# Kernel optimization log

Hardware: AMD Instinct MI355X
Metric: run time of the kernel (lower is better)

The kernel has to match this reference:

```python
import math
import jax, jax.numpy as jnp
from jax import lax


D_MODEL = 1024
BATCH = 8
SEQ = 2048
DEPTH = 1
DEC_BATCH = 128
DEC_SEQ = 4
PAST_LEN = 16384

D_SSM = D_MODEL
SSM_HEAD_DIM = 64
SSM_HEADS = D_SSM // SSM_HEAD_DIM
SSM_GROUPS = 2
SSM_STATE = 128
SSM_CONV = 4
SSM_CHUNK = 128
D_XBC = D_SSM + 2 * SSM_GROUPS * SSM_STATE
D_POOL = D_MODEL
POOL_WINDOWS = (2, 4, 8, 16)
POOL_GROUPS = len(POOL_WINDOWS)
POOL_GROUP_DIM = D_POOL // POOL_GROUPS
POOL_HIST = max(POOL_WINDOWS) - 1
D_MIX = D_SSM + D_POOL
D_IN_PROJ = D_SSM + D_XBC + SSM_HEADS + D_POOL
N_MEM = 256
MEM_HEADS = 4
MEM_HEAD_DIM = D_MODEL // MEM_HEADS
D_FF = 2816
FFN_CONV = 3
EPS = 1e-6


def rmsnorm(x, g):
    xf = x.astype(jnp.float32)
    y = xf * lax.rsqrt(jnp.mean(xf * xf, axis=-1, keepdims=True) + EPS)
    return (y * g.astype(jnp.float32)).astype(x.dtype)


def gated_group_rmsnorm(y, z, g):
    shp = y.shape
    t = (y * jax.nn.silu(z)).astype(jnp.float32).reshape(shp[:-1] + (SSM_GROUPS, shp[-1] // SSM_GROUPS))
    t = t * lax.rsqrt(jnp.mean(t * t, axis=-1, keepdims=True) + EPS)
    return (t.reshape(shp) * g.astype(jnp.float32)).astype(y.dtype)


def causal_dwconv(prev, x, w, b):
    width = w.shape[0]
    seqlen = x.shape[1]
    ext = jnp.concatenate([prev, x], axis=1)
    y = b + sum(ext[:, k:k + seqlen] * w[k] for k in range(width))
    return y, ext[:, ext.shape[1] - (width - 1):]


def ssd_chunked(x, dt, a, b_in, c_in, h0):
    bsz, seqlen, n_heads, hd = x.shape
    n_groups, n_state = b_in.shape[2], b_in.shape[3]
    rep = n_heads // n_groups
    q = min(SSM_CHUNK, seqlen)
    nc = -(-seqlen // q)
    pad = nc * q - seqlen
    f32 = jnp.float32

    def chunked(t):
        t = jnp.pad(t.astype(f32), [(0, 0), (0, pad)] + [(0, 0)] * (t.ndim - 2))
        return t.reshape((bsz, nc, q) + t.shape[2:])

    xdt = chunked(x * dt[..., None]).reshape(bsz, nc, q, n_groups, rep, hd)
    da = chunked(dt * a).reshape(bsz, nc, q, n_groups, rep)
    bc = chunked(b_in)
    cc = chunked(c_in)
    acs = jnp.cumsum(da, axis=2)
    seg = acs[:, :, :, None] - acs[:, :, None, :]
    causal = jnp.tril(jnp.ones((q, q), dtype=bool))[None, None, :, :, None, None]
    decay = jnp.where(causal, jnp.exp(jnp.where(causal, seg, 0.0)), 0.0)
    cb = jnp.einsum('bclgn,bcsgn->bclsg', cc, bc)
    y_diag = jnp.einsum('bclsg,bclsgr,bcsgrp->bclgrp', cb, decay, xdt)
    decay_end = jnp.exp(acs[:, :, -1:] - acs)
    chunk_states = jnp.einsum('bcsgn,bcsgr,bcsgrp->bcgrpn', bc, decay_end, xdt)
    chunk_decay = jnp.exp(acs[:, :, -1])

    def step(h, inp):
        s, dcy = inp
        return h * dcy[..., None, None] + s, h

    h_init = h0.astype(f32).reshape(bsz, n_groups, rep, hd, n_state)
    h_final, h_prev = lax.scan(step, h_init, (jnp.moveaxis(chunk_states, 1, 0), jnp.moveaxis(chunk_decay, 1, 0)))
    h_prev = jnp.moveaxis(h_prev, 0, 1)
    y_off = jnp.einsum('bclgn,bcgrpn,bclgr->bclgrp', cc, h_prev, jnp.exp(acs))
    y = (y_diag + y_off).reshape(bsz, nc * q, n_heads, hd)[:, :seqlen]
    return y.astype(x.dtype), h_final.reshape(bsz, n_heads, hd, n_state).astype(h0.dtype)


def multiscale_pool(prev, v, start):
    seqlen = v.shape[1]
    ext = jnp.concatenate([prev, v], axis=1)
    cs = jnp.pad(jnp.cumsum(ext.astype(jnp.float32), axis=1), [(0, 0), (1, 0), (0, 0)])
    pos = start + jnp.arange(seqlen)
    e = POOL_HIST + 1
    outs = []
    for gi, w in enumerate(POOL_WINDOWS):
        lo, hi = gi * POOL_GROUP_DIM, (gi + 1) * POOL_GROUP_DIM
        win = cs[:, e:e + seqlen, lo:hi] - cs[:, e - w:e - w + seqlen, lo:hi]
        cnt = jnp.minimum(pos + 1, w).astype(jnp.float32)[None, :, None]
        outs.append(win / cnt)
    pooled = jnp.concatenate(outs, axis=-1) - v.astype(jnp.float32)
    return pooled.astype(v.dtype), ext[:, ext.shape[1] - POOL_HIST:]


def memory_kv(mem, norm_memkv, w_mk, w_mv):
    bsz = mem.shape[0]
    hm = rmsnorm(mem, norm_memkv)
    k = (hm @ w_mk).reshape(bsz, N_MEM, MEM_HEADS, MEM_HEAD_DIM)
    v = (hm @ w_mv).reshape(bsz, N_MEM, MEM_HEADS, MEM_HEAD_DIM)
    return k, v


def hybrid_layer(x, mem_k, mem_v, ssm_h, conv_buf, pool_buf, ffn_buf, start,
                 norm_mix, w_in, ssm_conv_w, ssm_conv_b, ssm_dt_bias, ssm_a_log, ssm_d, ssm_norm,
                 w_pool, pool_scale, w_out, norm_mem, w_mq, w_mo,
                 norm_ffn, w_up, ffn_conv_w, ffn_conv_b, w_down):
    bsz, seqlen, _ = x.shape
    f32 = jnp.float32
    h = rmsnorm(x, norm_mix)
    proj = h @ w_in
    z, xbc, dt_raw, v_pool = jnp.split(proj, [D_SSM, D_SSM + D_XBC, D_SSM + D_XBC + SSM_HEADS], axis=-1)
    xbc, conv_new = causal_dwconv(conv_buf, xbc, ssm_conv_w, ssm_conv_b)
    xbc = jax.nn.silu(xbc)
    xs, b_ssm, c_ssm = jnp.split(xbc, [D_SSM, D_SSM + SSM_GROUPS * SSM_STATE], axis=-1)
    xs = xs.reshape(bsz, seqlen, SSM_HEADS, SSM_HEAD_DIM)
    dt = jax.nn.softplus((dt_raw + ssm_dt_bias).astype(f32))
    a = -jnp.exp(ssm_a_log.astype(f32))
    y, ssm_new = ssd_chunked(xs, dt, a,
                             b_ssm.reshape(bsz, seqlen, SSM_GROUPS, SSM_STATE),
                             c_ssm.reshape(bsz, seqlen, SSM_GROUPS, SSM_STATE), ssm_h)
    y = y + xs * ssm_d[:, None]
    y = gated_group_rmsnorm(y.reshape(bsz, seqlen, D_SSM), z, ssm_norm)
    pooled, pool_new = multiscale_pool(pool_buf, v_pool, start)
    pooled = jnp.einsum('blgc,gcd->blgd', pooled.reshape(bsz, seqlen, POOL_GROUPS, POOL_GROUP_DIM), w_pool)
    pooled = pooled.reshape(bsz, seqlen, D_POOL) * pool_scale
    x = x + jnp.concatenate([y, pooled], axis=-1) @ w_out
    h = rmsnorm(x, norm_mem)
    qm = (h @ w_mq).reshape(bsz, seqlen, MEM_HEADS, MEM_HEAD_DIM)
    s = jnp.einsum('blhd,bmhd->bhlm', qm, mem_k).astype(f32) * (MEM_HEAD_DIM ** -0.5)
    pr = jax.nn.softmax(s, axis=-1).astype(x.dtype)
    o = jnp.einsum('bhlm,bmhd->blhd', pr, mem_v).reshape(bsz, seqlen, D_MODEL)
    x = x + o @ w_mo
    h = rmsnorm(x, norm_ffn)
    u = h @ w_up
    u, ffn_new = causal_dwconv(ffn_buf, u, ffn_conv_w, ffn_conv_b)
    g, val = jnp.split(u, [D_FF], axis=-1)
    x = x + (jax.nn.silu(g) * val) @ w_down
    return x, ssm_new, conv_new, pool_new, ffn_new


def setup_inputs(seed: int = 0) -> dict:
    key = jax.random.key(seed)
    ks = iter(jax.random.split(key, 48))
    f32 = jnp.float32

    def nrm(shape, scale):
        return jax.random.normal(next(ks), shape, f32) * scale

    def gain(shape):
        return 1.0 + nrm(shape, 0.02)

    dt0 = jnp.exp(jax.random.uniform(next(ks), (DEPTH, SSM_HEADS), f32)
                  * (math.log(0.1) - math.log(0.001)) + math.log(0.001))
    dt_bias = dt0 + jnp.log(-jnp.expm1(-dt0))
    a_log = jnp.log(jax.random.uniform(next(ks), (DEPTH, SSM_HEADS), f32, 1.0, 16.0))
    return {
        'x_prompt': nrm((BATCH, SEQ, D_MODEL), 1.0),
        'x_sample': nrm((DEC_BATCH, DEC_SEQ, D_MODEL), 1.0),
        'mem_prompt': nrm((BATCH, N_MEM, D_MODEL), 1.0),
        'state_ssm': nrm((DEPTH, DEC_BATCH, SSM_HEADS, SSM_HEAD_DIM, SSM_STATE), 0.1),
        'state_ssm_conv': nrm((DEPTH, DEC_BATCH, SSM_CONV - 1, D_XBC), 1.0),
        'state_pool': nrm((DEPTH, DEC_BATCH, POOL_HIST, D_POOL), 1.0),
        'state_ffn_conv': nrm((DEPTH, DEC_BATCH, FFN_CONV - 1, 2 * D_FF), 1.0),
        'cache_mem_k': nrm((DEPTH, DEC_BATCH, N_MEM, MEM_HEADS, MEM_HEAD_DIM), 1.0),
        'cache_mem_v': nrm((DEPTH, DEC_BATCH, N_MEM, MEM_HEADS, MEM_HEAD_DIM), 1.0),
        'norm_mix': gain((DEPTH, D_MODEL)),
        'w_in': nrm((DEPTH, D_MODEL, D_IN_PROJ), D_MODEL ** -0.5),
        'ssm_conv_w': nrm((DEPTH, SSM_CONV, D_XBC), 0.5),
        'ssm_conv_b': nrm((DEPTH, D_XBC), 0.02),
        'ssm_dt_bias': dt_bias,
        'ssm_a_log': a_log,
        'ssm_d': 1.0 + nrm((DEPTH, SSM_HEADS), 0.1),
        'ssm_norm': gain((DEPTH, D_SSM)),
        'w_pool': nrm((DEPTH, POOL_GROUPS, POOL_GROUP_DIM, POOL_GROUP_DIM), POOL_GROUP_DIM ** -0.5),
        'pool_scale': 1.0 + nrm((DEPTH, D_POOL), 0.1),
        'w_out': nrm((DEPTH, D_MIX, D_MODEL), D_MIX ** -0.5),
        'norm_mem': gain((DEPTH, D_MODEL)),
        'norm_memkv': gain((DEPTH, D_MODEL)),
        'w_mq': nrm((DEPTH, D_MODEL, D_MODEL), D_MODEL ** -0.5),
        'w_mk': nrm((DEPTH, D_MODEL, D_MODEL), D_MODEL ** -0.5),
        'w_mv': nrm((DEPTH, D_MODEL, D_MODEL), D_MODEL ** -0.5),
        'w_mo': nrm((DEPTH, D_MODEL, D_MODEL), D_MODEL ** -0.5),
        'norm_ffn': gain((DEPTH, D_MODEL)),
        'w_up': nrm((DEPTH, D_MODEL, 2 * D_FF), D_MODEL ** -0.5),
        'ffn_conv_w': nrm((DEPTH, FFN_CONV, 2 * D_FF), 0.5),
        'ffn_conv_b': nrm((DEPTH, 2 * D_FF), 0.02),
        'w_down': nrm((DEPTH, D_FF, D_MODEL), D_FF ** -0.5),
        'final_norm': gain((D_MODEL,)),
    }


def reference(x_prompt, x_sample, mem_prompt, state_ssm, state_ssm_conv, state_pool, state_ffn_conv,
              cache_mem_k, cache_mem_v,
              norm_mix, w_in, ssm_conv_w, ssm_conv_b, ssm_dt_bias, ssm_a_log, ssm_d, ssm_norm,
              w_pool, pool_scale, w_out, norm_mem, norm_memkv, w_mq, w_mk, w_mv, w_mo,
              norm_ffn, w_up, ffn_conv_w, ffn_conv_b, w_down, final_norm):
    layer_params = [norm_mix, w_in, ssm_conv_w, ssm_conv_b, ssm_dt_bias, ssm_a_log, ssm_d, ssm_norm,
                    w_pool, pool_scale, w_out, norm_mem, w_mq, w_mo,
# ... rest of the reference not shown
```

## Files before the change

### kernel.hip

```cpp
#include <hip/hip_runtime.h>
#include <hip/hip_cooperative_groups.h>
#include <cstdio>
namespace cg = cooperative_groups;

typedef unsigned short bf16_t;
typedef short bf16x8 __attribute__((ext_vector_type(8)));
typedef short s16x4 __attribute__((ext_vector_type(4)));
typedef float f32x4 __attribute__((ext_vector_type(4)));
typedef unsigned u32x4 __attribute__((ext_vector_type(4)));
typedef unsigned u32x2 __attribute__((ext_vector_type(2)));
#define LDSB __attribute__((address_space(3)))

constexpr int TP = 16384, TS = 512, TT = TP + TS;
constexpr int NTHR = 512;
constexpr int LDS_BYTES = 139264 + 256;
constexpr float EPS = 1e-6f;
#ifndef PHASE_MASK
#define PHASE_MASK 0xFFFF
#endif
#ifndef REPEAT_MASK
#define REPEAT_MASK 0
#endif
#ifndef PROBE3
#define PROBE3 0
// ... 659 lines not shown
#pragma unroll
                    for (int e = 0; e < 8; ++e) o[(size_t)i * 1024 + e] = prev[(size_t)(i + 4) * 1024 + e]; }
            } else if (tl0 > 0) {
                for (int jj = 1; jj < win; ++jj) { float v[8]; unpack8(ld8(vp + (size_t)(t0 - jj) * 2560), v);
#pragma unroll
                    for (int e = 0; e < 8; ++e) sum[e] += v[e]; }
            }
            u32x4 rp[16];
#pragma unroll
            for (int j = 0; j < 16; ++j) { if (j < len) rp[j] = ld8(vp + (size_t)(t0 + j) * 2560); }
#pragma unroll
            for (int j = 0; j < 16; ++j) {
                if (j >= len) continue;
                float v[8], o8[8]; unpack8(rp[j], v);
                const int tl = tl0 + j;
                const float inv = 1.0f / (float)(samp ? win : (tl + 1 < win ? tl + 1 : win));
#pragma unroll
                for (int e = 0; e < 8; ++e) { sum[e] += v[e]; o8[e] = sum[e] * inv - v[e]; }
                *(u32x4*)((bf16_t*)(ws + W_MIX) + (size_t)(t0 + j) * 2048 + 1024 + c0) = pack8(o8);
                const int to = j - win + 1;
                if (samp) {
                    if (to >= 0) { float q[8]; unpack8(ld8(vp + (size_t)(t0 + to) * 2560), q);
#pragma unroll
                        for (int e = 0; e < 8; ++e) sum[e] -= q[e]; }
                    else {
#pragma unroll
                        for (int e = 0; e < 8; ++e) sum[e] -= prev[(size_t)(15 + to) * 1024 + e]; }
                    float* o = P->out + O_POOLS + (size_t)(bidx * 15 + 11 + j) * 1024 + c0;
#pragma unroll
                    for (int e = 0; e < 8; ++e) o[e] = v[e];
                } else {
                    if (tl0 + to >= 0) { float q[8]; unpack8(ld8(vp + (size_t)(t0 + to) * 2560), q);
#pragma unroll
                        for (int e = 0; e < 8; ++e) sum[e] -= q[e]; }
                    if (tl >= 2033) { float* o = P->out + O_POOLP + (size_t)(bidx * 15 + tl - 2033) * 1024 + c0;
#pragma unroll
                        for (int e = 0; e < 8; ++e) o[e] = v[e]; }
                }
            }
        }
    }
}

constexpr int CS_STR = 136;
constexpr int X_STR = 40;
__device__ __forceinline__ s16x4 tr_read(const bf16_t* p) { return __builtin_bit_cast(s16x4, __builtin_amdgcn_ds_read_tr16_b64_v4i16((LDSB s16x4*)p)); }

#define LDS_BARRIER() asm volatile("s_waitcnt lgkmcnt(0)\n\ts_barrier" ::: "memory")
__device__ __forceinline__ void ssd_prompt(PP P, int item, char* shm, const int tid) {
    const int w = tid >> 6, lane = tid & 63, fr = lane & 15, fq = lane >> 4;
    const int b = item >> 5, hd = (item >> 1) & 15, ph = item & 1, g = hd >> 3;
    const float a = -expf(P->a_log[hd]);
    const float Dh = P->ssm_d[hd];
    char* ws = P->ws;
    const bf16_t* xact = (const bf16_t*)(ws + W_XACT);
    const float* dtb = (const float*)(ws + W_DT);
    bf16_t* ybuf = (bf16_t*)(ws + W_Y);
    bf16_t* Cs = (bf16_t*)(shm);
    bf16_t* Bs = (bf16_t*)(shm + 34816);
    bf16_t* Xd = (bf16_t*)(shm + 69632);
    bf16_t* X2 = (bf16_t*)(shm + 69632 + 10240);
    bf16_t* Ht = (bf16_t*)(shm + 69632 + 20480);
    float* acs = (float*)(shm + 69632 + 30720);
    float* dts = (float*)(shm + 69632 + 31232);
    f32x4 Hacc[2];
    Hacc[0] = (f32x4){0.f, 0.f, 0.f, 0.f}; Hacc[1] = (f32x4){0.f, 0.f, 0.f, 0.f};
    const int q4 = fr >> 2, p4 = fr & 3;
    u32x4 pc[4], pb[4], px; float pd0, pd1;
    const int ls = tid >> 4, ln8 = (tid & 15) * 8;
    const int xs = tid >> 2, xp8 = (tid & 3) * 8;
#define SSD_PREFETCH(cc) do { const int _t0 = b * 2048 + (cc) * 128; \
        _Pragma("unroll") for (int i = 0; i < 4; ++i) { const bf16_t* src = xact + (size_t)(_t0 + ls + i * 32) * 1536 + g * 128 + ln8; pc[i] = *(const u32x4*)(src + 1280); pb[i] = *(const u32x4*)(src + 1024); } \
        px = *(const u32x4*)(xact + (size_t)(_t0 + xs) * 1536 + hd * 64 + ph * 32 + xp8); \
        pd0 = dtb[(size_t)(_t0 + 2 * lane) * 16 + hd]; pd1 = dtb[(size_t)(_t0 + 2 * lane + 1) * 16 + hd]; } while (0)
    SSD_PREFETCH(0);
    for (int c = 0; c < 16; ++c) {
        const int t0 = b * 2048 + c * 128;
        if (w == 0) {
            const float d0 = pd0, d1 = pd1;
            const float s = (d0 + d1) * a; float v = s;
#pragma unroll
            for (int off = 1; off < 64; off <<= 1) { const float t = __shfl_up(v, off); if (lane >= off) v += t; }
            const float excl = v - s;
            acs[2 * lane] = excl + d0 * a; acs[2 * lane + 1] = v; dts[2 * lane] = d0; dts[2 * lane + 1] = d1;
        }
#pragma unroll
        for (int pt = 0; pt < 2; ++pt) { u32x2 o; o.x = pk2(Hacc[pt][0], Hacc[pt][1]); o.y = pk2(Hacc[pt][2], Hacc[pt][3]); *(u32x2*)(Ht + (w * 16 + fr) * X_STR + pt * 16 + fq * 4) = o; }
#pragma unroll
        for (int i = 0; i < 4; ++i) { *(u32x4*)(Cs + (ls + i * 32) * CS_STR + ln8) = pc[i]; *(u32x4*)(Bs + (ls + i * 32) * CS_STR + ln8) = pb[i]; }
        LDS_BARRIER();
        {
            float x[8], xa[8], xb[8]; unpack8(px, x);
            const float dtv = dts[xs], dec = __expf(acs[127] - acs[xs]) * dtv;
#pragma unroll
            for (int e = 0; e < 8; ++e) { xa[e] = x[e] * dtv; xb[e] = x[e] * dec; }
            *(u32x4*)(Xd + xs * X_STR + xp8) = pack8(xa);
            *(u32x4*)(X2 + xs * X_STR + xp8) = pack8(xb);
        }
        if (c < 15) SSD_PREFETCH(c + 1);
        bf16x8 Cf[4];
#pragma unroll
        for (int kk = 0; kk < 4; ++kk) Cf[kk] = *(const bf16x8*)(Cs + (w * 16 + fr) * CS_STR + kk * 32 + fq * 8);
        const int lrow = w * 16 + fr; const float al = acs[lrow];
        bf16x8 Gf[4];
#pragma unroll
        for (int kk = 0; kk < 4; ++kk) {
            u32x2 half[2];
#pragma unroll
            for (int hh = 0; hh < 2; ++hh) {
                const int st = 2 * kk + hh;
                half[hh].x = 0u; half[hh].y = 0u;
                if (st <= w) {
                    f32x4 ga = (f32x4){0.f, 0.f, 0.f, 0.f};
#pragma unroll
                    for (int k2 = 0; k2 < 4; ++k2) { const bf16x8 Bf = *(const bf16x8*)(Bs + (st * 16 + fr) * CS_STR + k2 * 32 + fq * 8); ga = __builtin_amdgcn_mfma_f32_16x16x32_bf16(Bf, Cf[k2], ga, 0, 0, 0); }
                    const int s0 = st * 16 + fq * 4; const f32x4 as4 = *(const f32x4*)(acs + s0);
                    float gv[4];
#pragma unroll
                    for (int j = 0; j < 4; ++j) gv[j] = (s0 + j <= lrow) ? ga[j] * __expf(al - as4[j]) : 0.f;
                    half[hh].x = pk2(gv[0], gv[1]); half[hh].y = pk2(gv[2], gv[3]);
                }
            }
            u32x4 g4; g4.x = half[0].x; g4.y = half[0].y; g4.z = half[1].x; g4.w = half[1].y;
            Gf[kk] = __builtin_bit_cast(bf16x8, g4);
        }
        LDS_BARRIER();
        {
            f32x4 Yd[2], Yo[2];
            Yd[0] = Yd[1] = Yo[0] = Yo[1] = (f32x4){0.f, 0.f, 0.f, 0.f};
            const int nkk = (w >> 1) + 1;
#pragma unroll
            for (int kk = 0; kk < 4; ++kk) {
                if (kk < nkk) {
#pragma unroll
                    for (int pt = 0; pt < 2; ++pt) {
                        const bf16_t* base = Xd + (kk * 32 + fq * 4 + q4) * X_STR + pt * 16 + p4 * 4;
                        bf16x8 Xf; Xf.lo = tr_read(base); Xf.hi = tr_read(base + 16 * X_STR);
                        Yd[pt] = __builtin_amdgcn_mfma_f32_16x16x32_bf16(Xf, Gf[kk], Yd[pt], 0, 0, 0);
                    }
                }
            }
#pragma unroll
            for (int kk = 0; kk < 4; ++kk)
#pragma unroll
                for (int pt = 0; pt < 2; ++pt) {
                    const bf16_t* hbp = Ht + (kk * 32 + fq * 8 + q4) * X_STR + pt * 16 + p4 * 4;
                    bf16x8 Hf; Hf.lo = tr_read(hbp); Hf.hi = tr_read(hbp + 4 * X_STR);
                    Yo[pt] = __builtin_amdgcn_mfma_f32_16x16x32_bf16(Hf, Cf[kk], Yo[pt], 0, 0, 0);
                }
            const float el = __expf(al); const float rdt = Dh / dts[lrow];
#pragma unroll
            for (int pt = 0; pt < 2; ++pt) {
                const u32x2 xr = *(const u32x2*)(Xd + lrow * X_STR + pt * 16 + fq * 4);
                const f32x4 y = Yd[pt] + el * Yo[pt] + rdt * (f32x4){bflo(xr.x), bfhi(xr.x), bflo(xr.y), bfhi(xr.y)};
                u32x2 o; o.x = pk2(y[0], y[1]); o.y = pk2(y[2], y[3]);
                *(u32x2*)(ybuf + (size_t)(t0 + lrow) * 1024 + hd * 64 + ph * 32 + pt * 16 + fq * 4) = o;
            }
        }
        {
            const float dc = __expf(acs[127]);
            Hacc[0] *= dc; Hacc[1] *= dc;
#pragma unroll
            for (int kk = 0; kk < 4; ++kk) {
                const bf16_t* bb = Bs + (kk * 32 + fq * 8 + q4) * CS_STR + w * 16 + p4 * 4;
                bf16x8 Bf; Bf.lo = tr_read(bb); Bf.hi = tr_read(bb + 4 * CS_STR);
#pragma unroll
                for (int pt = 0; pt < 2; ++pt) {
                    const bf16_t* xb = X2 + (kk * 32 + fq * 8 + q4) * X_STR + pt * 16 + p4 * 4;
                    bf16x8 Xf; Xf.lo = tr_read(xb); Xf.hi = tr_read(xb + 4 * X_STR);
                    Hacc[pt] = __builtin_amdgcn_mfma_f32_16x16x32_bf16(Xf, Bf, Hacc[pt], 0, 0, 0);
                }
            }
        }
        LDS_BARRIER();
    }
#undef SSD_PREFETCH
    float* so = P->out + O_SSMP + ((size_t)(b * 16 + hd) * 64 + ph * 32) * 128;
#pragma unroll
    for (int pt = 0; pt < 2; ++pt)
#pragma unroll
        for (int j = 0; j < 4; ++j) so[(size_t)(pt * 16 + fq * 4 + j) * 128 + w * 16 + fr] = Hacc[pt][j];
}

template <int NI>
__device__ __forceinline__ void ssd_sample(PP P, int item0, int istride, const int tid) {
    const int p = tid >> 3, n0 = (tid & 7) * 16;
    char* ws = P->ws;
    const bf16_t* xact = (const bf16_t*)(ws + W_XACT);
    const float* dtb = (const float*)(ws + W_DT);
    bf16_t* ybuf = (bf16_t*)(ws + W_Y);
    f32x4 hs[NI][4]; u32x4 rb[NI][4][2], rc[NI][4][2]; float xv[NI][4], dtv[NI][4];
#pragma unroll
    for (int q = 0; q < NI; ++q) {
        const int item = item0 + q * istride, b = item >> 4, hd = item & 15, g = hd >> 3;
        const size_t sidx = ((size_t)(b * 16 + hd) * 64 + p) * 128 + n0;
#pragma unroll
        for (int i = 0; i < 4; ++i) hs[q][i] = __builtin_nontemporal_load((const f32x4*)(P->state_ssm + sidx + i * 4));
#pragma unroll
        for (int i = 0; i < 4; ++i) {
            const int t = TP + b * 4 + i;
            xv[q][i] = bf2f(xact[(size_t)t * 1536 + hd * 64 + p]);
            dtv[q][i] = dtb[(size_t)t * 16 + hd];
            rb[q][i][0] = ld8(xact + (size_t)t * 1536 + 1024 + g * 128 + n0); rb[q][i][1] = ld8(xact + (size_t)t * 1536 + 1024 + g * 128 + n0 + 8);
            rc[q][i][0] = ld8(xact + (size_t)t * 1536 + 1280 + g * 128 + n0); rc[q][i][1] = ld8(xact + (size_t)t * 1536 + 1280 + g * 128 + n0 + 8);
        }
    }
#pragma unroll
    for (int q = 0; q < NI; ++q) {
        const int item = item0 + q * istride, b = item >> 4, hd = item & 15;
        const float a = -expf(P->a_log[hd]);
        const float Dh = P->ssm_d[hd];
        const size_t sidx = ((size_t)(b * 16 + hd) * 64 + p) * 128 + n0;
        float h[16];
#pragma unroll
        for (int i = 0; i < 4; ++i) { h[i * 4] = hs[q][i][0]; h[i * 4 + 1] = hs[q][i][1]; h[i * 4 + 2] = hs[q][i][2]; h[i * 4 + 3] = hs[q][i][3]; }
#pragma unroll
        for (int i = 0; i < 4; ++i) {
            const int t = TP + b * 4 + i;
            const float dA = __expf(dtv[q][i] * a), dx = dtv[q][i] * xv[q][i];
            float Bv[16], Cv[16];
            { float t8[8]; unpack8(rb[q][i][0], t8);
#pragma unroll
              for (int e = 0; e < 8; ++e) Bv[e] = t8[e];
              unpack8(rb[q][i][1], t8);
#pragma unroll
              for (int e = 0; e < 8; ++e) Bv[8 + e] = t8[e];
              unpack8(rc[q][i][0], t8);
#pragma unroll
              for (int e = 0; e < 8; ++e) Cv[e] = t8[e];
              unpack8(rc[q][i][1], t8);
#pragma unroll
              for (int e = 0; e < 8; ++e) Cv[8 + e] = t8[e]; }
            float part = 0.f;
#pragma unroll
            for (int e = 0; e < 16; ++e) { h[e] = h[e] * dA + dx * Bv[e]; part += h[e] * Cv[e]; }
            part += __shfl_xor(part, 1); part += __shfl_xor(part, 2); part += __shfl_xor(part, 4);
            if ((tid & 7) == 0) ybuf[(size_t)t * 1024 + hd * 64 + p] = f2bf(part + Dh * xv[q][i]);
        }
        float* so = P->out + O_SSMS + sidx;
#pragma unroll
        for (int i = 0; i < 4; ++i) __builtin_nontemporal_store((f32x4){h[i * 4], h[i * 4 + 1], h[i * 4 + 2], h[i * 4 + 3]}, (f32x4*)(so + i * 4));
    }
}

__device__ __forceinline__ void phase_gatednorm(PP P, int gw, int nw, const int tid) {
    const int lane = tid & 63;
    char* ws = P->ws;
    const bf16_t* ybuf = (const bf16_t*)(ws + W_Y); const bf16_t* zbuf = (const bf16_t*)(ws + W_Z);
    bf16_t* mix = (bf16_t*)(ws + W_MIX);
    for (int row0 = gw; row0 < TT; row0 += 4 * nw) {
        u32x2 yv[4][4], zv[4][4];
#pragma unroll
        for (int r = 0; r < 4; ++r) { const int row = row0 + r * nw; if (row < TT) {
#pragma unroll
            for (int j = 0; j < 4; ++j) { yv[r][j] = *(const u32x2*)(ybuf + (size_t)row * 1024 + j * 256 + lane * 4); zv[r][j] = *(const u32x2*)(zbuf + (size_t)row * 1024 + j * 256 + lane * 4); } } }
#pragma unroll
        for (int r = 0; r < 4; ++r) { const int row = row0 + r * nw; if (row < TT) {
            float t[4][4]; float ss0 = 0.f, ss1 = 0.f;
#pragma unroll
            for (int j = 0; j < 4; ++j) {
                const float y0 = bflo(yv[r][j].x), y1 = bfhi(yv[r][j].x), y2 = bflo(yv[r][j].y), y3 = bfhi(yv[r][j].y);
                const float z0 = bflo(zv[r][j].x), z1 = bfhi(zv[r][j].x), z2 = bflo(zv[r][j].y), z3 = bfhi(zv[r][j].y);
                t[j][0] = y0 * silu_f(z0); t[j][1] = y1 * silu_f(z1); t[j][2] = y2 * silu_f(z2); t[j][3] = y3 * silu_f(z3);
                const float q = t[j][0] * t[j][0] + t[j][1] * t[j][1] + t[j][2] * t[j][2] + t[j][3] * t[j][3];
                if (j < 2) ss0 += q; else ss1 += q;
            }
            ss0 = wave_sum(ss0); ss1 = wave_sum(ss1);
            const float r0 = rsqrtf(ss0 * (1.0f / 512.0f) + EPS), r1 = rsqrtf(ss1 * (1.0f / 512.0f) + EPS);
#pragma unroll
            for (int j = 0; j < 4; ++j) {
                const float rr = j < 2 ? r0 : r1;
                const f32x4 g4 = *(const f32x4*)(P->ssm_norm + j * 256 + lane * 4);
                u32x2 o; o.x = pk2(t[j][0] * rr * g4[0], t[j][1] * rr * g4[1]); o.y = pk2(t[j][2] * rr * g4[2], t[j][3] * rr * g4[3]);
                *(u32x2*)(mix + (size_t)row * 2048 + j * 256 + lane * 4) = o;
            }
        } }
    }
}

__device__ __forceinline__ void phase_norm(PP P, const float* gain, bool final_out, int gw, int nw, const int tid) {
    const int lane = tid & 63;
    char* ws = P->ws;
    const bf16_t* hb = (const bf16_t*)(ws + W_H);
    const float* ss3 = (const float*)(ws + W_SS3);
    for (int row0 = gw; row0 < TT; row0 += 4 * nw) {
        u32x2 xv[4][4]; float sq[4];
#pragma unroll
        for (int r = 0; r < 4; ++r) { const int row = row0 + r * nw; if (row < TT) { sq[r] = ss3[row];
#pragma unroll
            for (int j = 0; j < 4; ++j) xv[r][j] = *(const u32x2*)(hb + (size_t)row * 1024 + j * 256 + lane * 4); } }
#pragma unroll
        for (int r = 0; r < 4; ++r) { const int row = row0 + r * nw; if (row < TT) {
            const float rstd = rsqrtf(sq[r] * (1.0f / 1024.0f) + EPS);
#pragma unroll
            for (int j = 0; j < 4; ++j) {
                const f32x4 g4 = *(const f32x4*)(gain + j * 256 + lane * 4);
                const f32x4 x = (f32x4){bflo(xv[r][j].x), bfhi(xv[r][j].x), bflo(xv[r][j].y), bfhi(xv[r][j].y)};
                __builtin_nontemporal_store(x * rstd * g4, (f32x4*)(P->out + O_YP + (size_t)row * 1024 + j * 256 + lane * 4));
            }
        } }
    }
}

__device__ __forceinline__ void attn_sample(PP P, int item, char* shm, const int tid) {
    const int w = tid >> 6, lane = tid & 63, fr = lane & 15, fq = lane >> 4;
    const int b = item >> 2, hh = item & 3;
    char* ws = P->ws;
    const bf16_t* qb = (const bf16_t*)(ws + W_Q);
    float* sc = (float*)shm;
    float* part = (float*)(shm + 4096);
    const float* vp = P->cache_v + ((size_t)(b * 256 + w * 32) * 4 + hh) * 256 + lane * 4;
    f32x4 v0[16], v1[16];
#pragma unroll
    for (int mm = 0; mm < 16; ++mm) v0[mm] = __builtin_nontemporal_load((const f32x4*)(vp + (size_t)mm * 1024));
    bf16x8 qf[8];
#pragma unroll
    for (int kk = 0; kk < 8; ++kk) {
        bf16x8 z = {0, 0, 0, 0, 0, 0, 0, 0};
        if (fr < 4) z = *(const bf16x8*)(qb + (size_t)(TP + b * 4 + fr) * 1024 + hh * 256 + kk * 32 + fq * 8);
        qf[kk] = z;
    }
#pragma unroll
    for (int mt = 0; mt < 2; ++mt) {
        const int key = w * 32 + mt * 16 + fr;
        const float* kp = P->cache_k + ((size_t)(b * 256 + key) * 4 + hh) * 256 + fq * 8;
        f32x4 k0[8], k1[8];
#pragma unroll
        for (int kk = 0; kk < 8; ++kk) { k0[kk] = __builtin_nontemporal_load((const f32x4*)(kp + kk * 32)); k1[kk] = __builtin_nontemporal_load((const f32x4*)(kp + kk * 32 + 4)); }
        f32x4 acc = (f32x4){0.f, 0.f, 0.f, 0.f};
#pragma unroll
        for (int kk = 0; kk < 8; ++kk) {
            u32x4 pk; pk.x = pk2(k0[kk][0], k0[kk][1]); pk.y = pk2(k0[kk][2], k0[kk][3]); pk.z = pk2(k1[kk][0], k1[kk][1]); pk.w = pk2(k1[kk][2], k1[kk][3]);
            acc = __builtin_amdgcn_mfma_f32_16x16x32_bf16(qf[kk], __builtin_bit_cast(bf16x8, pk), acc, 0, 0, 0);
        }
        if (fq == 0) {
#pragma unroll
            for (int j = 0; j < 4; ++j) sc[j * 256 + w * 32 + mt * 16 + fr] = acc[j];
        }
    }
    LDS_BARRIER();
#pragma unroll
    for (int mm = 0; mm < 16; ++mm) v1[mm] = __builtin_nontemporal_load((const f32x4*)(vp + (size_t)(16 + mm) * 1024));
    if (w < 4) {
        f32x4 s = *(const f32x4*)(sc + w * 256 + lane * 4);
        float m = fmaxf(fmaxf(s[0], s[1]), fmaxf(s[2], s[3])); m = wave_max(m);
        s[0] = __expf(s[0] - m); s[1] = __expf(s[1] - m); s[2] = __expf(s[2] - m); s[3] = __expf(s[3] - m);
        float su = (s[0] + s[1]) + (s[2] + s[3]); su = wave_sum(su);
        const float inv = 1.0f / su;
        *(f32x4*)(sc + w * 256 + lane * 4) = s * inv;
    }
    LDS_BARRIER();
    {
        f32x4 o[4];
#pragma unroll
        for (int i = 0; i < 4; ++i) o[i] = (f32x4){0.f, 0.f, 0.f, 0.f};
#pragma unroll
        for (int mm = 0; mm < 16; ++mm) {
#pragma unroll
            for (int i = 0; i < 4; ++i) o[i] += sc[i * 256 + w * 32 + mm] * v0[mm];
        }
#pragma unroll
        for (int mm = 0; mm < 16; ++mm) {
#pragma unroll
            for (int i = 0; i < 4; ++i) o[i] += sc[i * 256 + w * 32 + 16 + mm] * v1[mm];
        }
#pragma unroll
        for (int i = 0; i < 4; ++i) *(f32x4*)(part + (w * 4 + i) * 256 + lane * 4) = o[i];
    }
    LDS_BARRIER();
    {
        const int i = tid >> 7, d2 = (tid & 127) * 2;
        float s0 = 0.f, s1 = 0.f;
#pragma unroll
        for (int ww = 0; ww < 8; ++ww) { s0 += part[(ww * 4 + i) * 256 + d2]; s1 += part[(ww * 4 + i) * 256 + d2 + 1]; }
        *(unsigned*)((bf16_t*)(ws + W_O) + (size_t)(TP + b * 4 + i) * 1024 + hh * 256 + d2) = pk2(s0, s1);
    }
    LDS_BARRIER();
}

__device__ __forceinline__ void phase_ffnconv(PP P, int gtid, int nthreads) {
    char* ws = P->ws;
    const bf16_t* u = (const bf16_t*)(ws + W_U);
    bf16_t* act = (bf16_t*)(ws + W_ACT);
    for (int idx = gtid; idx < 1152 * 352; idx += nthreads) {
        const int run = idx / 352, cg = idx % 352;
        const bool samp = run >= 1024;
        int t0, len, bidx, tl0;
        if (!samp) { t0 = run * 16; len = 16; bidx = t0 >> 11; tl0 = t0 & 2047; } else { bidx = run - 1024; t0 = TP + bidx * 4; len = 4; tl0 = 0; }
        const int cgc = cg * 8, cvc = 2816 + cg * 8;
        float wg0[8], wg1[8], wg2[8], wv0[8], wv1[8], wv2[8], bg[8], bv[8], hg0[8], hg1[8], hv0[8], hv1[8];
#pragma unroll
        for (int e = 0; e < 8; ++e) {
            wg0[e] = P->ffn_w[cgc + e]; wg1[e] = P->ffn_w[5632 + cgc + e]; wg2[e] = P->ffn_w[11264 + cgc + e];
            wv0[e] = P->ffn_w[cvc + e]; wv1[e] = P->ffn_w[5632 + cvc + e]; wv2[e] = P->ffn_w[11264 + cvc + e];
            bg[e] = P->ffn_b[cgc + e]; bv[e] = P->ffn_b[cvc + e];
        }
        if (samp) {
#pragma unroll
            for (int e = 0; e < 8; ++e) {
                hg0[e] = P->state_ffn[(size_t)(bidx * 2 + 0) * 5632 + cgc + e]; hg1[e] = P->state_ffn[(size_t)(bidx * 2 + 1) * 5632 + cgc + e];
                hv0[e] = P->state_ffn[(size_t)(bidx * 2 + 0) * 5632 + cvc + e]; hv1[e] = P->state_ffn[(size_t)(bidx * 2 + 1) * 5632 + cvc + e];
            }
        } else if (tl0 > 0) {
            unpack8(ld8(u + (size_t)(t0 - 2) * 5632 + cgc), hg0); unpack8(ld8(u + (size_t)(t0 - 1) * 5632 + cgc), hg1);
            unpack8(ld8(u + (size_t)(t0 - 2) * 5632 + cvc), hv0); unpack8(ld8(u + (size_t)(t0 - 1) * 5632 + cvc), hv1);
        } else {
#pragma unroll
            for (int e = 0; e < 8; ++e) { hg0[e] = 0.f; hg1[e] = 0.f; hv0[e] = 0.f; hv1[e] = 0.f; }
        }
        for (int jb = 0; jb < len; jb += 8) {
        u32x4 rg[8], rv[8];
        const bf16_t* ub = u + (size_t)(t0 + jb) * 5632 + cgc;
#pragma unroll
        for (int jj = 0; jj < 8; ++jj) { if (jb + jj < len) { rg[jj] = ld8(ub + (size_t)jj * 5632); rv[jj] = ld8(ub + (size_t)jj * 5632 + 2816); } }
#pragma unroll
        for (int jj = 0; jj < 8; ++jj) {
            const int j = jb + jj;
            if (j < len) {
            float ug[8], uv[8], o8[8];
            unpack8(rg[jj], ug); unpack8(rv[jj], uv);
#pragma unroll
            for (int e = 0; e < 8; ++e) {
                const float gc = bg[e] + wg0[e] * hg0[e] + wg1[e] * hg1[e] + wg2[e] * ug[e];
                const float vc = bv[e] + wv0[e] * hv0[e] + wv1[e] * hv1[e] + wv2[e] * uv[e];
                o8[e] = silu_f(gc) * vc;
            }
            *(u32x4*)(act + (size_t)(t0 + j) * 2816 + cgc) = pack8(o8);
            float* o = nullptr;
            if (samp) { if (j >= 2) o = P->out + O_FFNS + (size_t)(bidx * 2 + j - 2) * 5632; }
            else { const int tl = tl0 + j; if (tl >= 2046) o = P->out + O_FFNP + (size_t)(bidx * 2 + tl - 2046) * 5632; }
            if (o) {
#pragma unroll
                for (int e = 0; e < 8; ++e) { o[cgc + e] = ug[e]; o[cvc + e] = uv[e]; }
            }
#pragma unroll
            for (int e = 0; e < 8; ++e) { hg0[e] = hg1[e]; hg1[e] = ug[e]; hv0[e] = hv1[e]; hv1[e] = uv[e]; }
            }
        }
        }
    }
}

#define XB_TMO      128
#define XB_XCNT(j)  (256  + 64 * (j))
#define XB_XSUB(j)  (1280 + 64 * (j))
#define XB_XGEN(j)  (2304 + 64 * (j))
#define XB_TOP      3328
#define XB_TOPGEN   3392
#define XCD_BAR_WORDS 3456
#define XB_SPIN_CAP (1u << 20)
__device__ __forceinline__ unsigned xb_ld(unsigned* p)              { return __hip_atomic_load(p, __ATOMIC_RELAXED, __HIP_MEMORY_SCOPE_AGENT); }
__device__ __forceinline__ unsigned xb_add(unsigned* p, unsigned v) { return __hip_atomic_fetch_add(p, v, __ATOMIC_RELAXED, __HIP_MEMORY_SCOPE_AGENT); }
__device__ __forceinline__ unsigned xb_xcc_id() { return (unsigned)__builtin_amdgcn_s_getreg((3 << 11) | 20) & 0xFu; }
#define XB_SPIN(cond, bar) do { unsigned _sp = 0; while (cond) { \
    if ((++_sp & 255u) == 0u) { if (xb_ld(&(bar)[XB_TMO])) break; if (_sp > XB_SPIN_CAP) { atomicAdd(&(bar)[XB_TMO], 1u); break; } } } } while (0)
__device__ __forceinline__ void xcd_barrier_complete(unsigned* bar, unsigned x, unsigned& nloc, unsigned& nx) {
    const unsigned G = gridDim.x;
    unsigned sum, cnt, mine, sp = 0u;
    for (;;) {
        sum = 0u; cnt = 0u; mine = 0u;
#pragma unroll
        for (unsigned j = 0; j < 16; ++j) { const unsigned c = xb_ld(&bar[XB_XCNT(j)]); sum += c; cnt += (c > 0u) ? 1u : 0u; mine = (j == x) ? c : mine; }
        if (sum == G) break;
        __builtin_amdgcn_s_sleep(1);
        if ((++sp & 255u) == 0u) { if (xb_ld(&bar[XB_TMO])) break; if (sp > XB_SPIN_CAP) { atomicAdd(&bar[XB_TMO], 1u); break; } }
    }
    nloc = mine > 0u ? mine : 1u; nx = cnt > 0u ? cnt : 1u;
}
__device__ __forceinline__ void xcd_barrier(unsigned* bar, volatile LDSB unsigned* st, const int tid) {
    asm volatile("s_waitcnt vmcnt(0)" ::: "memory");
    __syncthreads();
    if (tid == 0) {
        const unsigned x = xb_xcc_id();
        __builtin_amdgcn_s_waitcnt(0);
        unsigned nloc = st[0], nx = st[1];
        if (nloc == 0u) { xcd_barrier_complete(bar, x, nloc, nx); st[0] = nloc; st[1] = nx; }
        const unsigned old = xb_add(&bar[XB_XSUB(x)], 1u);
        const unsigned gen = old / nloc;
        if (old + 1u == (gen + 1u) * nloc) {
            __builtin_amdgcn_fence(__ATOMIC_RELEASE, "agent");
            asm volatile("s_waitcnt vmcnt(0)" ::: "memory");
            const unsigned og = xb_add(&bar[XB_TOP], 1u);
            const unsigned tg = og / nx;
            if (og + 1u == (tg + 1u) * nx) xb_add(&bar[XB_TOPGEN], 1u);
            else XB_SPIN(xb_ld(&bar[XB_TOPGEN]) == tg, bar);
            __builtin_amdgcn_fence(__ATOMIC_ACQUIRE, "agent");
            xb_add(&bar[XB_XGEN(x)], 1u);
            asm volatile("s_waitcnt vmcnt(0)" ::: "memory");
        } else {
            XB_SPIN(xb_ld(&bar[XB_XGEN(x)]) == gen, bar);
            __builtin_amdgcn_fence(__ATOMIC_ACQUIRE, "agent");
            asm volatile("s_waitcnt vmcnt(0)" ::: "memory");
        }
    }
    __syncthreads();
}

extern __shared__ __attribute__((aligned(16))) char smem[];

__global__ void __launch_bounds__(NTHR) hybrid_fwd(Params Pin) {
    char* shm = smem;
    volatile LDSB unsigned* bst = (volatile LDSB unsigned*)(smem + 139264);
    if (threadIdx.x == 0) { bst[0] = 0u; bst[1] = 0u; (void)xb_add((unsigned*)(Pin.ws + W_BAR) + XB_XCNT(xb_xcc_id()), 1u); }
    __syncthreads();
    for (int ph = Pin.ph_lo; ph < Pin.ph_hi; ++ph) {
        if (ph == 6 || ph == 11) continue;
        const int reps = ((REPEAT_MASK >> ph) & 1) ? 2 : 1;
        for (int rep = 0; rep < reps; ++rep) {
        if (rep > 0) xcd_barrier((unsigned*)(Pin.ws + W_BAR), bst, threadIdx.x);
        int tid = threadIdx.x, blk = blockIdx.x, nblk = gridDim.x;
        asm volatile("" : "+v"(tid));
        asm volatile("" : "+s"(blk), "+s"(nblk));
        PP P = (PP)__builtin_amdgcn_kernarg_segment_ptr();
        asm volatile("" : "+s"(P));
        const int lb = (blk & 7) * (nblk >> 3) + (blk >> 3);
        const int gtid = blk * NTHR + tid, nthreads = nblk * NTHR;
        const int gw = blk * 8 + (tid >> 6), nw = nblk * 8;
        switch (ph) {
#if PHASE_MASK & 1
        case 0: phase_prep(P, shm, blk, nblk, tid); break;
#endif
#if PHASE_MASK & 4
        case 2: phase_convpool(P, gtid, nthreads); break;
#endif
#if PHASE_MASK & 8
        case 3:
            if (blk & 1) { int it = blk; for (; it + nblk < 2048; it += 2 * nblk) ssd_sample<2>(P, it, nblk, tid); for (; it < 2048; it += nblk) ssd_sample<1>(P, it, nblk, tid); }
            for (int it = blk; it < 256; it += nblk) ssd_prompt(P, it, shm, tid);
            if (!(blk & 1)) { int it = blk; for (; it + nblk < 2048; it += 2 * nblk) ssd_sample<2>(P, it, nblk, tid); for (; it < 2048; it += nblk) ssd_sample<1>(P, it, nblk, tid); }
            break;
#endif
#if PHASE_MASK & 16
        case 4: phase_gatednorm(P, gw, nw, tid); break;
#endif
#if PHASE_MASK & 64
        case 6: phase_norm(P, P->norm_mem, false, gw, nw, tid); break;
        case 11: phase_norm(P, P->norm_ffn, false, gw, nw, tid); break;
        case 15: phase_norm(P, P->final_norm, true, gw, nw, tid); break;
#endif
#if PHASE_MASK & 8192
        case 13: phase_ffnconv(P, gtid, nthreads); break;
#endif
        default: break;
        }
#if PHASE_MASK & 256
        if (ph == 8 && (blk & 1)) { for (int it = blk; it < 512; it += nblk) attn_sample(P, it, shm, tid); __syncthreads(); }
#endif
#if PHASE_MASK & 2
        if (ph == 1 || ph == 5 || ph == 7 || ph == 8 || ph == 9 || ph == 10 || ph == 12 || ph == 14) gemm_phase(P, ph, shm, lb, blk, nblk, tid);
#endif
#if PHASE_MASK & 256
        if (ph == 9 && !(blk & 1)) { for (int it = blk; it < 512; it += nblk) attn_sample(P, it, shm, tid); }
#endif
        }
        if (ph + 1 < Pin.ph_hi && ph != 8) xcd_barrier((unsigned*)(Pin.ws + W_BAR), bst, threadIdx.x);
        if (ph == 8) { asm volatile("s_waitcnt vmcnt(0)" ::: "memory"); __syncthreads(); }
        if (EXTRA_SYNCS && ph == 0) { for (int i = 0; i < EXTRA_SYNCS; ++i) xcd_barrier((unsigned*)(Pin.ws + W_BAR), bst, threadIdx.x); }
    }
}

extern "C" void kernel_launch(void* const* d_in, const int* in_sizes, int n_in, void* d_out, int out_size, void* d_ws, size_t ws_size, hipStream_t stream) {
    static int grid_blocks = 0;
    if (!grid_blocks) {
        int dev = 0, cus = 0, per_cu = 0;
        hipGetDevice(&dev);
        hipDeviceGetAttribute(&cus, hipDeviceAttributeMultiprocessorCount, dev);
        hipFuncSetAttribute((const void*)hybrid_fwd, hipFuncAttributeMaxDynamicSharedMemorySize, LDS_BYTES);
        hipOccupancyMaxActiveBlocksPerMultiprocessor(&per_cu, hybrid_fwd, NTHR, LDS_BYTES);
        if (per_cu < 1) per_cu = 1;
        grid_blocks = cus * 1;
        grid_blocks &= ~7;
        if (grid_blocks < 8) grid_blocks = 8;
    }
    Params p{};
    const float* const* in = (const float* const*)d_in;
    p.x_prompt = in[0]; p.x_sample = in[1]; p.mem_prompt = in[2]; p.state_ssm = in[3]; p.state_conv = in[4]; p.state_pool = in[5]; p.state_ffn = in[6];
    p.cache_k = in[7]; p.cache_v = in[8]; p.norm_mix = in[9]; p.w_in = in[10]; p.conv_w = in[11]; p.conv_b = in[12]; p.dt_bias = in[13]; p.a_log = in[14];
    p.ssm_d = in[15]; p.ssm_norm = in[16]; p.w_pool = in[17]; p.pool_scale = in[18]; p.w_out = in[19]; p.norm_mem = in[20]; p.norm_memkv = in[21];
    p.w_mq = in[22]; p.w_mk = in[23]; p.w_mv = in[24]; p.w_mo = in[25]; p.norm_ffn = in[26]; p.w_up = in[27]; p.ffn_w = in[28]; p.ffn_b = in[29];
    p.w_down = in[30]; p.final_norm = in[31];
    p.out = (float*)d_out; p.ws = (char*)d_ws; p.ph_lo = 0; p.ph_hi = 16;
    hipMemsetAsync((char*)d_ws + W_BAR, 0, 16384, stream);
    void* args[] = {&p};
    hipError_t e = hipLaunchCooperativeKernel((const void*)hybrid_fwd, dim3(grid_blocks), dim3(NTHR), args, LDS_BYTES, stream);
    if (e != hipSuccess) fprintf(stderr, "cooperative launch failed: %s (grid %d)\n", hipGetErrorString(e), grid_blocks);
}
```

Measured before the change: 1.152 ms.

## Process two attention items per block, four waves each, in sample memory attention

The sample memory cross-attention now handles two (batch, head) items per call, each on half the block's waves. Each wave covers 64 keys instead of 32 and streams V in four double-buffered 16-row loads. The final reduction sums four partials with vector loads instead of eight with scalar loads. This halves the number of barrier-separated iterations per block, at the cost of more per-wave serial work and idle waves when the item count is odd.

```diff
diff --git a/kernel.hip b/kernel.hip
--- a/kernel.hip
+++ b/kernel.hip
@@ -985,78 +985,99 @@
     }
 }
 
-__device__ __forceinline__ void attn_sample(PP P, int item, char* shm, const int tid) {
+__device__ __forceinline__ void attn_sample(PP P, int item0, int item1, char* shm, const int tid) {
     const int w = tid >> 6, lane = tid & 63, fr = lane & 15, fq = lane >> 4;
-    const int b = item >> 2, hh = item & 3;
+    const int half = w >> 2, w4 = w & 3;
+    const int item = half ? item1 : item0;
+    const bool act = item >= 0;
+    const int b = act ? item >> 2 : 0, hh = item & 3;
     char* ws = P->ws;
     const bf16_t* qb = (const bf16_t*)(ws + W_Q);
-    float* sc = (float*)shm;
-    float* part = (float*)(shm + 4096);
-    const float* vp = P->cache_v + ((size_t)(b * 256 + w * 32) * 4 + hh) * 256 + lane * 4;
-    f32x4 v0[16], v1[16];
-#pragma unroll
-    for (int mm = 0; mm < 16; ++mm) v0[mm] = __builtin_nontemporal_load((const f32x4*)(vp + (size_t)mm * 1024));
-    bf16x8 qf[8];
-#pragma unroll
-    for (int kk = 0; kk < 8; ++kk) {
-        bf16x8 z = {0, 0, 0, 0, 0, 0, 0, 0};
-        if (fr < 4) z = *(const bf16x8*)(qb + (size_t)(TP + b * 4 + fr) * 1024 + hh * 256 + kk * 32 + fq * 8);
-        qf[kk] = z;
-    }
-#pragma unroll
-    for (int mt = 0; mt < 2; ++mt) {
-        const int key = w * 32 + mt * 16 + fr;
-        const float* kp = P->cache_k + ((size_t)(b * 256 + key) * 4 + hh) * 256 + fq * 8;
-        f32x4 k0[8], k1[8];
-#pragma unroll
-        for (int kk = 0; kk < 8; ++kk) { k0[kk] = __builtin_nontemporal_load((const f32x4*)(kp + kk * 32)); k1[kk] = __builtin_nontemporal_load((const f32x4*)(kp + kk * 32 + 4)); }
-        f32x4 acc = (f32x4){0.f, 0.f, 0.f, 0.f};
+    float* sc = (float*)shm + half * 1024;
+    float* part = (float*)(shm + 8192) + half * 4096;
+    const float* vp = P->cache_v + ((size_t)(b * 256 + w4 * 64) * 4 + hh) * 256 + lane * 4;
+    f32x4 va[16], vb[16];
+    if (act) {
+#pragma unroll
+        for (int mm = 0; mm < 16; ++mm) va[mm] = __builtin_nontemporal_load((const f32x4*)(vp + (size_t)mm * 1024));
+    }
+    if (act) {
+        bf16x8 qf[8];
 #pragma unroll
         for (int kk = 0; kk < 8; ++kk) {
-            u32x4 pk; pk.x = pk2(k0[kk][0], k0[kk][1]); pk.y = pk2(k0[kk][2], k0[kk][3]); pk.z = pk2(k1[kk][0], k1[kk][1]); pk.w = pk2(k1[kk][2], k1[kk][3]);
-            acc = __builtin_amdgcn_mfma_f32_16x16x32_bf16(qf[kk], __builtin_bit_cast(bf16x8, pk), acc, 0, 0, 0);
-        }
-        if (fq == 0) {
-#pragma unroll
-            for (int j = 0; j < 4; ++j) sc[j * 256 + w * 32 + mt * 16 + fr] = acc[j];
+            bf16x8 z = {0, 0, 0, 0, 0, 0, 0, 0};
+            if (fr < 4) z = *(const bf16x8*)(qb + (size_t)(TP + b * 4 + fr) * 1024 + hh * 256 + kk * 32 + fq * 8);
+            qf[kk] = z;
+        }
+#pragma unroll
+        for (int mt = 0; mt < 4; ++mt) {
+            const int key = w4 * 64 + mt * 16 + fr;
+            const float* kp = P->cache_k + ((size_t)(b * 256 + key) * 4 + hh) * 256 + fq * 8;
+            f32x4 k0[8], k1[8];
+#pragma unroll
+            for (int kk = 0; kk < 8; ++kk) { k0[kk] = __builtin_nontemporal_load((const f32x4*)(kp + kk * 32)); k1[kk] = __builtin_nontemporal_load((const f32x4*)(kp + kk * 32 + 4)); }
+            f32x4 acc = (f32x4){0.f, 0.f, 0.f, 0.f};
+#pragma unroll
+            for (int kk = 0; kk < 8; ++kk) {
+                u32x4 pk; pk.x = pk2(k0[kk][0], k0[kk][1]); pk.y = pk2(k0[kk][2], k0[kk][3]); pk.z = pk2(k1[kk][0], k1[kk][1]); pk.w = pk2(k1[kk][2], k1[kk][3]);
+                acc = __builtin_amdgcn_mfma_f32_16x16x32_bf16(qf[kk], __builtin_bit_cast(bf16x8, pk), acc, 0, 0, 0);
+            }
+            if (fq == 0) {
+#pragma unroll
+                for (int j = 0; j < 4; ++j) sc[j * 256 + w4 * 64 + mt * 16 + fr] = acc[j];
+            }
         }
     }
     LDS_BARRIER();
-#pragma unroll
-    for (int mm = 0; mm < 16; ++mm) v1[mm] = __builtin_nontemporal_load((const f32x4*)(vp + (size_t)(16 + mm) * 1024));
-    if (w < 4) {
-        f32x4 s = *(const f32x4*)(sc + w * 256 + lane * 4);
+    if (act) {
+#pragma unroll
+        for (int mm = 0; mm < 16; ++mm) vb[mm] = __builtin_nontemporal_load((const f32x4*)(vp + (size_t)(16 + mm) * 1024));
+        f32x4 s = *(const f32x4*)(sc + w4 * 256 + lane * 4);
         float m = fmaxf(fmaxf(s[0], s[1]), fmaxf(s[2], s[3])); m = wave_max(m);
         s[0] = __expf(s[0] - m); s[1] = __expf(s[1] - m); s[2] = __expf(s[2] - m); s[3] = __expf(s[3] - m);
         float su = (s[0] + s[1]) + (s[2] + s[3]); su = wave_sum(su);
         const float inv = 1.0f / su;
-        *(f32x4*)(sc + w * 256 + lane * 4) = s * inv;
+        *(f32x4*)(sc + w4 * 256 + lane * 4) = s * inv;
     }
     LDS_BARRIER();
-    {
+    if (act) {
         f32x4 o[4];
 #pragma unroll
         for (int i = 0; i < 4; ++i) o[i] = (f32x4){0.f, 0.f, 0.f, 0.f};
 #pragma unroll
         for (int mm = 0; mm < 16; ++mm) {
 #pragma unroll
-            for (int i = 0; i < 4; ++i) o[i] += sc[i * 256 + w * 32 + mm] * v0[mm];
-        }
+            for (int i = 0; i < 4; ++i) o[i] += sc[i * 256 + w4 * 64 + mm] * va[mm];
+        }
+#pragma unroll
+        for (int mm = 0; mm < 16; ++mm) va[mm] = __builtin_nontemporal_load((const f32x4*)(vp + (size_t)(32 + mm) * 1024));
 #pragma unroll
         for (int mm = 0; mm < 16; ++mm) {
 #pragma unroll
-            for (int i = 0; i < 4; ++i) o[i] += sc[i * 256 + w * 32 + 16 + mm] * v1[mm];
-        }
-#pragma unroll
-        for (int i = 0; i < 4; ++i) *(f32x4*)(part + (w * 4 + i) * 256 + lane * 4) = o[i];
+            for (int i = 0; i < 4; ++i) o[i] += sc[i * 256 + w4 * 64 + 16 + mm] * vb[mm];
+        }
+#pragma unroll
+        for (int mm = 0; mm < 16; ++mm) vb[mm] = __builtin_nontemporal_load((const f32x4*)(vp + (size_t)(48 + mm) * 1024));
+#pragma unroll
+        for (int mm = 0; mm < 16; ++mm) {
+#pragma unroll
+            for (int i = 0; i < 4; ++i) o[i] += sc[i * 256 + w4 * 64 + 32 + mm] * va[mm];
+        }
+#pragma unroll
+        for (int mm = 0; mm < 16; ++mm) {
+#pragma unroll
+            for (int i = 0; i < 4; ++i) o[i] += sc[i * 256 + w4 * 64 + 48 + mm] * vb[mm];
+        }
+#pragma unroll
+        for (int i = 0; i < 4; ++i) *(f32x4*)(part + (w4 * 4 + i) * 256 + lane * 4) = o[i];
     }
     LDS_BARRIER();
-    {
-        const int i = tid >> 7, d2 = (tid & 127) * 2;
-        float s0 = 0.f, s1 = 0.f;
-#pragma unroll
-        for (int ww = 0; ww < 8; ++ww) { s0 += part[(ww * 4 + i) * 256 + d2]; s1 += part[(ww * 4 + i) * 256 + d2 + 1]; }
-        *(unsigned*)((bf16_t*)(ws + W_O) + (size_t)(TP + b * 4 + i) * 1024 + hh * 256 + d2) = pk2(s0, s1);
+    if (act) {
+        f32x4 r = *(const f32x4*)(part + (0 * 4 + w4) * 256 + lane * 4);
+#pragma unroll
+        for (int ww = 1; ww < 4; ++ww) r += *(const f32x4*)(part + (ww * 4 + w4) * 256 + lane * 4);
+        u32x2 o; o.x = pk2(r[0], r[1]); o.y = pk2(r[2], r[3]);
+        *(u32x2*)((bf16_t*)(ws + W_O) + (size_t)(TP + b * 4 + w4) * 1024 + hh * 256 + lane * 4) = o;
     }
     LDS_BARRIER();
 }
@@ -1227,13 +1248,13 @@
         default: break;
         }
 #if PHASE_MASK & 256
-        if (ph == 8 && (blk & 1)) { for (int it = blk; it < 512; it += nblk) attn_sample(P, it, shm, tid); __syncthreads(); }
+        if (ph == 8 && (blk & 1)) { for (int it = blk; it < 512; it += 2 * nblk) attn_sample(P, it, it + nblk < 512 ? it + nblk : -1, shm, tid); __syncthreads(); }
 #endif
 #if PHASE_MASK & 2
         if (ph == 1 || ph == 5 || ph == 7 || ph == 8 || ph == 9 || ph == 10 || ph == 12 || ph == 14) gemm_phase(P, ph, shm, lb, blk, nblk, tid);
 #endif
 #if PHASE_MASK & 256
-        if (ph == 9 && !(blk & 1)) { for (int it = blk; it < 512; it += nblk) attn_sample(P, it, shm, tid); }
+        if (ph == 9 && !(blk & 1)) { for (int it = blk; it < 512; it += 2 * nblk) attn_sample(P, it, it + nblk < 512 ? it + nblk : -1, shm, tid); }
 #endif
         }
         if (ph + 1 < Pin.ph_hi && ph != 8) xcd_barrier((unsigned*)(Pin.ws + W_BAR), bst, threadIdx.x);
```

Result: no change. 1.152 ms (-0.0%).
